# Performance work log

Hardware: AMD Instinct MI355X
Metric: run time of the kernel (lower is better)

The kernel has to match this reference:

```python
"""Two-layer hybrid decoder trunk (causal).

Even layers: one combined input projection whose columns are split between
  (A) stick-breaking attention, 8 heads x 64 (no softmax, no positions, strictly causal)
  (B) multi-scale causal pooling, 4 channel groups x 128 (windows 2/4/8/16)
  outputs concatenated -> one output projection.
Odd layers: (C) S5-style block-diagonal complex linear state-space layer
  (64 groups of 16 channels, 64 complex states per group) + GELU + GLU.
Every layer then cross-attends (4 heads) into 256 memory tokens and applies a
gated MLP with a width-3 causal depthwise convolution after the up-projection.
Pre-RMSNorm before every sub-layer, plain residual adds, final RMSNorm.

Inputs:  x (BATCH, SEQ, D_MODEL), mem (BATCH, 256, D_MODEL), parameters.
Output:  (BATCH, SEQ, D_MODEL).
"""
import math
import jax
import jax.numpy as jnp
from jax import lax

D_MODEL = 1024
BATCH = 16
SEQ = 2048
DEPTH = 2

N_EVEN = (DEPTH + 1) // 2
N_ODD = DEPTH // 2
SB_HEADS = 8
SB_HEAD_DIM = 64
SB_WIDTH = SB_HEADS * SB_HEAD_DIM
QUERY_BLOCK = 128
POOL_WINDOWS = (2, 4, 8, 16)
POOL_WIDTH = D_MODEL - SB_WIDTH
POOL_GROUP = POOL_WIDTH // len(POOL_WINDOWS)
AB_IN_WIDTH = 3 * SB_WIDTH + POOL_WIDTH
SSM_WIDTH = D_MODEL
SSM_GROUP = 16
SSM_GROUPS = SSM_WIDTH // SSM_GROUP
SSM_STATE = 64
DT_MIN = 1e-3
DT_MAX = 1e-1
MEM_LEN = 256
XA_HEADS = 4
XA_HEAD_DIM = D_MODEL // XA_HEADS
D_FF = 2816
CONV_WIDTH = 3
EPS = 1e-6


def rmsnorm(x, g):
    xf = x.astype(jnp.float32)
    xf = xf * lax.rsqrt(jnp.mean(xf * xf, axis=-1, keepdims=True) + EPS)
    return (xf * g.astype(jnp.float32)).astype(x.dtype)


def stick_breaking_attention(q, k, v):
    """q, k, v: (B, S, H, dh) -> (B, S, H, dh).
    A[t,s] = beta[t,s] * prod_{s<j<t} (1 - beta[t,j]), beta = sigmoid(q.k/sqrt(dh)), s < t."""
    seq = q.shape[1]
    scale = q.shape[-1] ** -0.5
    outs = []
    for t0 in range(0, seq, QUERY_BLOCK):
        t1 = t0 + QUERY_BLOCK
        z = jnp.einsum('bqhd,bkhd->bhqk', q[:, t0:t1], k[:, :t1]).astype(jnp.float32) * scale
        causal = jnp.arange(t1)[None, :] < (t0 + jnp.arange(QUERY_BLOCK))[:, None]
        log_beta = jax.nn.log_sigmoid(z)
        log_keep = jnp.where(causal, log_beta - z, 0.0)
        after = lax.cumsum(log_keep, axis=3, reverse=True) - log_keep
        w = jnp.where(causal, jnp.exp(log_beta + after), 0.0)
        outs.append(jnp.einsum('bhqk,bkhd->bqhd', w.astype(v.dtype), v[:, :t1]))
    return jnp.concatenate(outs, axis=1)


def multiscale_pool(u, w_grp, scale):
    """u: (B, S, POOL_WIDTH). Group g: trailing-window mean over POOL_WINDOWS[g]
    positions minus the token, then per-group linear map and per-channel scale."""
    bsz, seq, _ = u.shape
    ug = u.astype(jnp.float32).reshape(bsz, seq, len(POOL_WINDOWS), POOL_GROUP)
    cs = jnp.concatenate([jnp.zeros_like(ug[:, :1]), jnp.cumsum(ug, axis=1)], axis=1)
    t = jnp.arange(seq)
    pooled = []
    for g, win in enumerate(POOL_WINDOWS):
        cs_g = cs[:, :, g]
        lo = jnp.maximum(t + 1 - win, 0)
        cnt = jnp.minimum(t + 1, win).astype(jnp.float32)[None, :, None]
        mean = (cs_g[:, 1:] - cs_g[:, lo]) / cnt
        pooled.append(mean - ug[:, :, g])
    p = jnp.stack(pooled, axis=2)
    y = jnp.einsum('bsgc,gcd->bsgd', p, w_grp.astype(jnp.float32)).reshape(bsz, seq, POOL_WIDTH)
    return (y * scale.astype(jnp.float32)).astype(u.dtype)


def _complex_linear_combine(left, right):
    a1r, a1i, b1r, b1i = left
    a2r, a2i, b2r, b2i = right
    ar = a1r * a2r - a1i * a2i
    ai = a1r * a2i + a1i * a2r
    br = a2r * b1r - a2i * b1i + b2r
    bi = a2r * b1i + a2i * b1r + b2i
    return (ar, ai, br, bi)


def s5_ssm(u, lam_re, lam_im, log_dt, b_re, b_im, c_re, c_im, d_skip):
    """u: (B, S, SSM_WIDTH). Each group of 16 channels drives a 64-dim complex
    diagonal state (MIMO). ZOH discretisation; h_t = Lbar h_{t-1} + Bbar u_t;
    y = Re(C h) + D u. Returns float32 (B, S, SSM_WIDTH)."""
    bsz, seq, _ = u.shape
    f32 = jnp.float32
    uf = u.astype(f32)
    ug = uf.reshape(bsz, seq, SSM_GROUPS, SSM_GROUP)
    lam_re = lam_re.astype(f32)
    lam_im = lam_im.astype(f32)
    dt = jnp.exp(log_dt.astype(f32))[:, None]
    mag = jnp.exp(lam_re * dt)
    ang = lam_im * dt
    lb_re = mag * jnp.cos(ang)
    lb_im = mag * jnp.sin(ang)
    n_re = lb_re - 1.0
    den = lam_re * lam_re + lam_im * lam_im
    coef_re = (n_re * lam_re + lb_im * lam_im) / den
    coef_im = (lb_im * lam_re - n_re * lam_im) / den
    b_re = b_re.astype(f32)
    b_im = b_im.astype(f32)
    bb_re = coef_re[..., None] * b_re - coef_im[..., None] * b_im
    bb_im = coef_re[..., None] * b_im + coef_im[..., None] * b_re
    bu_re = jnp.einsum('bsgc,gpc->bsgp', ug, bb_re)
    bu_im = jnp.einsum('bsgc,gpc->bsgp', ug, bb_im)
    a_re = jnp.broadcast_to(lb_re, (1, seq) + lb_re.shape)
    a_im = jnp.broadcast_to(lb_im, (1, seq) + lb_im.shape)
    _, _, h_re, h_im = lax.associative_scan(
        _complex_linear_combine, (a_re, a_im, bu_re, bu_im), axis=1)
    y = (jnp.einsum('bsgp,gcp->bsgc', h_re, c_re.astype(f32))
         - jnp.einsum('bsgp,gcp->bsgc', h_im, c_im.astype(f32)))
    return y.reshape(bsz, seq, SSM_WIDTH) + d_skip.astype(f32) * uf


def memory_cross_attention(h, mem_n, w_q, w_kv, w_o):
    """h: (B, S, D), mem_n: (B, M, D) -> (B, S, D); 4-head softmax attention into memory."""
    bsz, seq, _ = h.shape
    m = mem_n.shape[1]
    q = (h @ w_q).reshape(bsz, seq, XA_HEADS, XA_HEAD_DIM)
    k, v = jnp.split(mem_n @ w_kv, 2, axis=-1)
    k = k.reshape(bsz, m, XA_HEADS, XA_HEAD_DIM)
    v = v.reshape(bsz, m, XA_HEADS, XA_HEAD_DIM)
    scores = jnp.einsum('bshd,bmhd->bhsm', q, k).astype(jnp.float32) * (XA_HEAD_DIM ** -0.5)
    p = jax.nn.softmax(scores, axis=-1).astype(v.dtype)
    o = jnp.einsum('bhsm,bmhd->bshd', p, v).reshape(bsz, seq, D_MODEL)
    return o @ w_o


def conv_gated_mlp(h, w_up, conv_w, conv_b, w_down):
    """Up-projection -> causal depthwise conv (3 taps) -> SiLU gate -> down-projection."""
    up = h @ w_up
    seq = up.shape[1]
    padded = jnp.pad(up, ((0, 0), (CONV_WIDTH - 1, 0), (0, 0)))
    conv = conv_b
    for i in range(CONV_WIDTH):
        conv = conv + conv_w[i] * padded[:, i:i + seq]
    val, gate = jnp.split(conv, 2, axis=-1)
    return (jax.nn.silu(gate) * val) @ w_down


def setup_inputs(seed: int = 0) -> dict:
    key = jax.random.key(seed)
    ks = iter(jax.random.split(key, 40))

    def nrm(shape, fan_in):
        return jax.random.normal(next(ks), shape, jnp.float32) * (fan_in ** -0.5)

    def gain(shape):
        return 1.0 + 0.02 * jax.random.normal(next(ks), shape, jnp.float32)

    n_arange = jnp.arange(SSM_STATE, dtype=jnp.float32)
    return {
        "x": jax.random.normal(next(ks), (BATCH, SEQ, D_MODEL), jnp.float32),
        "mem": jax.random.normal(next(ks), (BATCH, MEM_LEN, D_MODEL), jnp.float32),
        "norm_mix": gain((DEPTH, D_MODEL)),
        "norm_xattn": gain((DEPTH, D_MODEL)),
        "norm_ffn": gain((DEPTH, D_MODEL)),
        "norm_mem": gain((D_MODEL,)),
        "norm_final": gain((D_MODEL,)),
        "ab_w_in": nrm((N_EVEN, D_MODEL, AB_IN_WIDTH), D_MODEL),
        "pool_w": nrm((N_EVEN, len(POOL_WINDOWS), POOL_GROUP, POOL_GROUP), POOL_GROUP),
        "pool_scale": gain((N_EVEN, POOL_WIDTH)),
        "ab_w_out": nrm((N_EVEN, SB_WIDTH + POOL_WIDTH, D_MODEL), SB_WIDTH + POOL_WIDTH),
        "ssm_w_in": nrm((N_ODD, D_MODEL, SSM_WIDTH), D_MODEL),
        "ssm_lam_re": -0.5 + 0.01 * jax.random.normal(next(ks), (N_ODD, SSM_GROUPS, SSM_STATE), jnp.float32),
        "ssm_lam_im": math.pi * n_arange + 0.01 * jax.random.normal(next(ks), (N_ODD, SSM_GROUPS, SSM_STATE), jnp.float32),
        "ssm_log_dt": jax.random.uniform(next(ks), (N_ODD, SSM_GROUPS), jnp.float32,
                                         math.log(DT_MIN), math.log(DT_MAX)),
        "ssm_b_re": nrm((N_ODD, SSM_GROUPS, SSM_STATE, SSM_GROUP), 2 * SSM_GROUP),
        "ssm_b_im": nrm((N_ODD, SSM_GROUPS, SSM_STATE, SSM_GROUP), 2 * SSM_GROUP),
        "ssm_c_re": nrm((N_ODD, SSM_GROUPS, SSM_GROUP, SSM_STATE), SSM_STATE),
        "ssm_c_im": nrm((N_ODD, SSM_GROUPS, SSM_GROUP, SSM_STATE), SSM_STATE),
        "ssm_d": jax.random.normal(next(ks), (N_ODD, SSM_WIDTH), jnp.float32),
        "ssm_w_glu": nrm((N_ODD, SSM_WIDTH, 2 * D_MODEL), SSM_WIDTH),
        "xa_w_q": nrm((DEPTH, D_MODEL, D_MODEL), D_MODEL),
        "xa_w_kv": nrm((DEPTH, D_MODEL, 2 * D_MODEL), D_MODEL),
        "xa_w_o": nrm((DEPTH, D_MODEL, D_MODEL), D_MODEL),
        "ffn_w_up": nrm((DEPTH, D_MODEL, 2 * D_FF), D_MODEL),
        "ffn_conv_w": nrm((DEPTH, CONV_WIDTH, 2 * D_FF), CONV_WIDTH),
        "ffn_conv_b": 0.01 * jax.random.normal(next(ks), (DEPTH, 2 * D_FF), jnp.float32),
        "ffn_w_down": nrm((DEPTH, D_FF, D_MODEL), D_FF),
    }


def reference(x, mem, norm_mix, norm_xattn, norm_ffn, norm_mem, norm_final,
              ab_w_in, pool_w, pool_scale, ab_w_out,
              ssm_w_in, ssm_lam_re, ssm_lam_im, ssm_log_dt, ssm_b_re, ssm_b_im,
              ssm_c_re, ssm_c_im, ssm_d, ssm_w_glu,
              xa_w_q, xa_w_kv, xa_w_o,
              ffn_w_up, ffn_conv_w, ffn_conv_b, ffn_w_down):
    bsz, seq, _ = x.shape
    mem_n = rmsnorm(mem, norm_mem)
    for layer in range(DEPTH):
        h = rmsnorm(x, norm_mix[layer])
        if layer % 2 == 0:
            e = layer // 2
            proj = h @ ab_w_in[e]
            q, k, v, u = jnp.split(proj, [SB_WIDTH, 2 * SB_WIDTH, 3 * SB_WIDTH], axis=-1)
            q = q.reshape(bsz, seq, SB_HEADS, SB_HEAD_DIM)
            k = k.reshape(bsz, seq, SB_HEADS, SB_HEAD_DIM)
            v = v.reshape(bsz, seq, SB_HEADS, SB_HEAD_DIM)
            a_out = stick_breaking_attention(q, k, v).reshape(bsz, seq, SB_WIDTH)
            p_out = multiscale_pool(u, pool_w[e], pool_scale[e])
            mix = jnp.concatenate([a_out, p_out], axis=-1) @ ab_w_out[e]
        else:
            o = layer // 2
            u = h @ ssm_w_in[o]
            y = s5_ssm(u, ssm_lam_re[o], ssm_lam_im[o], ssm_log_dt[o], ssm_b_re[o],
                       ssm_b_im[o], ssm_c_re[o], ssm_c_im[o], ssm_d[o])
            glu = jax.nn.gelu(y).astype(x.dtype) @ ssm_w_glu[o]
            val, gate = jnp.split(glu, 2, axis=-1)
            mix = val * jax.nn.sigmoid(gate)
        x = x + mix
        x = x + memory_cross_attention(rmsnorm(x, norm_xattn[layer]), mem_n,
                                       xa_w_q[layer], xa_w_kv[layer], xa_w_o[layer])
        x = x + conv_gated_mlp(rmsnorm(x, norm_ffn[layer]), ffn_w_up[layer],
                               ffn_conv_w[layer], ffn_conv_b[layer], ffn_w_down[layer])
    return rmsnorm(x, norm_final)
```

## Files before the change

### kernel.hip

```cpp
#include <hip/hip_runtime.h>
#include <hip/hip_cooperative_groups.h>
#include <cstdio>
#include <cstdint>
namespace cg = cooperative_groups;

#ifndef MK_MULTI_LAUNCH
#define MK_MULTI_LAUNCH 0
#endif

#define LAS __attribute__((address_space(3)))
typedef unsigned short bf16_t;
typedef short bf16x8 __attribute__((ext_vector_type(8)));
typedef short s16x4 __attribute__((ext_vector_type(4)));
typedef float f32x4 __attribute__((ext_vector_type(4)));
typedef float f32x16 __attribute__((ext_vector_type(16)));
typedef unsigned u32x4 __attribute__((ext_vector_type(4)));
typedef unsigned u32x2 __attribute__((ext_vector_type(2)));

constexpr int MTOK = 32768, DM = 1024, SEQ = 2048, NBATCH = 16, DFF = 2816, DFF2 = 5632, MEMTOK = 4096;
constexpr int MHALF = 16384;
constexpr float EPS = 1e-6f;
constexpr float LOG2E = 1.4426950408889634f, LN2 = 0.6931471805599453f;

constexpr size_t MiB = 1u << 20;
// ... 645 lines not shown
    bf16_t* We = Wend + (size_t)g * 256 * 512;
    for (int idx = tid; idx < 256 * 64; idx += 512) {
        const int j = idx >> 6, k8 = (idx & 63) * 8; float v[8];
        if (j < 128) { const int p = j & 63, im = j >> 6, s = k8 >> 4, ci = k8 & 15; const float lr = Lre[(31 - s) * 64 + p], li = Lim[(31 - s) * 64 + p];
#pragma unroll
            for (int e = 0; e < 8; ++e) { const float br = Bre[p * 16 + ci + e], bi = Bim[p * 16 + ci + e]; v[e] = im ? (lr * bi + li * br) : (lr * br - li * bi); }
        } else {
#pragma unroll
            for (int e = 0; e < 8; ++e) v[e] = 0.f;
        }
        u32x4 w; w.x = cvt_pk_bf16(v[0], v[1]); w.y = cvt_pk_bf16(v[2], v[3]); w.z = cvt_pk_bf16(v[4], v[5]); w.w = cvt_pk_bf16(v[6], v[7]);
        *(u32x4*)(We + (size_t)j * 512 + k8) = w;
    }
    __syncthreads();
}


template <int W> __device__ __forceinline__ u32x4 pool_item(const bf16_t* up, int t) {
    const int cnt = (t + 1 < W) ? t + 1 : W;
    u32x4 v[W];
#pragma unroll
    for (int i = 0; i < W; ++i) v[i] = (i < cnt) ? *(const u32x4*)(up - (size_t)i * 1536) : (u32x4){0u, 0u, 0u, 0u};
    float s[8];
#pragma unroll
    for (int j = 0; j < 8; ++j) s[j] = 0.f;
#pragma unroll
    for (int i = 0; i < W; ++i) { s[0] += bflo(v[i].x); s[1] += bfhi(v[i].x); s[2] += bflo(v[i].y); s[3] += bfhi(v[i].y); s[4] += bflo(v[i].z); s[5] += bfhi(v[i].z); s[6] += bflo(v[i].w); s[7] += bfhi(v[i].w); }
    const float inv = 1.0f / (float)cnt;
    u32x4 w; w.x = cvt_pk_bf16(s[0] * inv - bflo(v[0].x), s[1] * inv - bfhi(v[0].x)); w.y = cvt_pk_bf16(s[2] * inv - bflo(v[0].y), s[3] * inv - bfhi(v[0].y));
    w.z = cvt_pk_bf16(s[4] * inv - bflo(v[0].z), s[5] * inv - bfhi(v[0].z)); w.w = cvt_pk_bf16(s[6] * inv - bflo(v[0].w), s[7] * inv - bfhi(v[0].w));
    return w;
}

__device__ __forceinline__ void bf8_to_f(const u32x4 v, float (&f)[8]) { f[0] = bflo(v.x); f[1] = bfhi(v.x); f[2] = bflo(v.y); f[3] = bfhi(v.y); f[4] = bflo(v.z); f[5] = bfhi(v.z); f[6] = bflo(v.w); f[7] = bfhi(v.w); }
template <int W> __device__ __forceinline__ void pool_segment(const bf16_t* up, bf16_t* op, int t0) {
    float s[8];
#pragma unroll
    for (int j = 0; j < 8; ++j) s[j] = 0.f;
#pragma unroll
    for (int i = 1; i < W; ++i) {
        u32x4 v = (u32x4){0u, 0u, 0u, 0u};
        if (t0 - i >= 0) v = *(const u32x4*)(up - (size_t)i * 1536);
        float f[8]; bf8_to_f(v, f);
#pragma unroll
        for (int j = 0; j < 8; ++j) s[j] += f[j];
    }
#pragma unroll 4
    for (int r = 0; r < 32; ++r) {
        const int t = t0 + r;
        const u32x4 vc = *(const u32x4*)(up + (size_t)r * 1536);
        u32x4 vo = (u32x4){0u, 0u, 0u, 0u};
        if (t - (W - 1) >= 0) vo = *(const u32x4*)(up + (size_t)(r - (W - 1)) * 1536);
        float fc[8], fo[8]; bf8_to_f(vc, fc); bf8_to_f(vo, fo);
        const float inv = 1.0f / (float)((t + 1 < W) ? t + 1 : W);
        float o[8];
#pragma unroll
        for (int j = 0; j < 8; ++j) { s[j] += fc[j]; o[j] = s[j] * inv - fc[j]; s[j] -= fo[j]; }
        u32x4 w; w.x = cvt_pk_bf16(o[0], o[1]); w.y = cvt_pk_bf16(o[2], o[3]); w.z = cvt_pk_bf16(o[4], o[5]); w.w = cvt_pk_bf16(o[6], o[7]);
        *(u32x4*)(op + (size_t)r * DM) = w;
    }
}

__device__ __forceinline__ int crow(int r, int hi) { return (r & 3) + 8 * (r >> 2) + 4 * hi; }
__device__ __forceinline__ void sb_attn_task(const bf16_t* __restrict__ QKU, const bf16_t* __restrict__ VT, bf16_t* __restrict__ CAT, int b, int h, int qb, int lane) {
    const int r32 = lane & 31, hi = lane >> 5;
    const size_t tok0 = (size_t)b * SEQ; const int q0 = qb * 32;
    const bf16_t* qp = QKU + (tok0 + q0 + r32) * 1536 + h * 64 + 8 * hi;
    bf16x8 qf[4];
#pragma unroll
    for (int j = 0; j < 4; ++j) qf[j] = *(const bf16x8*)(qp + 16 * j);
    const bf16_t* kp = QKU + (tok0 + r32) * 1536 + 512 + h * 64 + 8 * hi;
    const bf16_t* vp = VT + (size_t)(h * 64 + r32) * VT_LD + tok0 + 4 * hi;
    f32x16 o0, o1;
#pragma unroll
    for (int r = 0; r < 16; ++r) { o0[r] = 0.f; o1[r] = 0.f; }
    float carry = 1.0f;
    bf16x8 kf[4]; s16x4 va[2][4]; bf16x8 k1[4]; s16x4 v1[2][4];
#define SB_LOAD(KF, VA, K0) do { const int k0_ = (K0); \
        _Pragma("unroll") for (int j = 0; j < 4; ++j) KF[j] = *(const bf16x8*)(kp + (size_t)k0_ * 1536 + 16 * j); \
        _Pragma("unroll") for (int dh = 0; dh < 2; ++dh) _Pragma("unroll") for (int c = 0; c < 4; ++c) VA[dh][c] = *(const s16x4*)(vp + (size_t)dh * 32 * VT_LD + k0_ + 8 * c); } while (0)
    asm volatile("s_waitcnt vmcnt(0)" ::: "memory");
    SB_LOAD(kf, va, q0);
    SB_LOAD(k1, v1, qb > 0 ? q0 - 32 : q0);
    for (int kt = qb; kt >= 0; --kt) {
        bf16x8 kn[4]; s16x4 vn[2][4];
        SB_LOAD(kn, vn, kt >= 2 ? (kt - 2) * 32 : 0);
        f32x16 s;
#pragma unroll
        for (int r = 0; r < 16; ++r) s[r] = 0.f;
#pragma unroll
        for (int j = 0; j < 4; ++j) s = __builtin_amdgcn_mfma_f32_32x32x16_bf16(kf[j], qf[j], s, 0, 0, 0);
        const bool diag = (kt == qb);
        float omb[16], bt[16];
#pragma unroll
        for (int r = 0; r < 16; ++r) {
            const float z2 = fminf(s[r] * (0.125f * LOG2E), 100.0f);
            const float e = fexp2(z2);
            const float ob = frcp(1.0f + e);
            const bool valid = !diag || (crow(r, hi) < r32);
            omb[r] = valid ? ob : 1.0f; bt[r] = valid ? e * ob : 0.0f;
        }
        float gp[4], pg[4];
#pragma unroll
        for (int g = 0; g < 4; ++g) { gp[g] = (omb[4 * g] * omb[4 * g + 1]) * (omb[4 * g + 2] * omb[4 * g + 3]); pg[g] = partner32(gp[g], hi); }
        float tp[4];
        tp[3] = 1.0f; tp[2] = gp[3] * pg[3]; tp[1] = tp[2] * (gp[2] * pg[2]); tp[0] = tp[1] * (gp[1] * pg[1]);
        const float total = tp[0] * (gp[0] * pg[0]);
        float w[16];
#pragma unroll
        for (int g = 0; g < 4; ++g) {
            const float base = carry * tp[g] * (hi ? 1.0f : pg[g]);
            const float a3 = base, a2 = a3 * omb[4 * g + 3], a1 = a2 * omb[4 * g + 2], a0 = a1 * omb[4 * g + 1];
            w[4 * g + 3] = bt[4 * g + 3] * a3;
            w[4 * g + 2] = bt[4 * g + 2] * a2;
            w[4 * g + 1] = bt[4 * g + 1] * a1;
            w[4 * g + 0] = bt[4 * g + 0] * a0;
        }
        carry *= total;
        u32x4 p0, p1;
        p0.x = cvt_pk_bf16(w[0], w[1]); p0.y = cvt_pk_bf16(w[2], w[3]); p0.z = cvt_pk_bf16(w[4], w[5]); p0.w = cvt_pk_bf16(w[6], w[7]);
        p1.x = cvt_pk_bf16(w[8], w[9]); p1.y = cvt_pk_bf16(w[10], w[11]); p1.z = cvt_pk_bf16(w[12], w[13]); p1.w = cvt_pk_bf16(w[14], w[15]);
        const bf16x8 pb0 = __builtin_bit_cast(bf16x8, p0), pb1 = __builtin_bit_cast(bf16x8, p1);
#define VA8(dh, c) (bf16x8){va[dh][c][0], va[dh][c][1], va[dh][c][2], va[dh][c][3], va[dh][(c) + 1][0], va[dh][(c) + 1][1], va[dh][(c) + 1][2], va[dh][(c) + 1][3]}
        const bf16x8 a00 = VA8(0, 0), a02 = VA8(0, 2), a10 = VA8(1, 0), a12 = VA8(1, 2);
#undef VA8
        o0 = __builtin_amdgcn_mfma_f32_32x32x16_bf16(a00, pb0, o0, 0, 0, 0);
        o0 = __builtin_amdgcn_mfma_f32_32x32x16_bf16(a02, pb1, o0, 0, 0, 0);
        o1 = __builtin_amdgcn_mfma_f32_32x32x16_bf16(a10, pb0, o1, 0, 0, 0);
        o1 = __builtin_amdgcn_mfma_f32_32x32x16_bf16(a12, pb1, o1, 0, 0, 0);
        __builtin_amdgcn_sched_barrier(0);
        asm volatile("s_nop 15\n\ts_nop 15\n\ts_nop 15\n\ts_nop 15\n\ts_nop 15" ::: "memory");
        asm volatile("" :: "v"(a00), "v"(a02), "v"(a10), "v"(a12), "v"(pb0), "v"(pb1), "v"(kf[0]), "v"(kf[1]), "v"(kf[2]), "v"(kf[3]));
        __builtin_amdgcn_sched_barrier(0);
        if (__all(carry == 0.0f)) break;
#pragma unroll
        for (int j = 0; j < 4; ++j) { kf[j] = k1[j]; k1[j] = kn[j]; }
#pragma unroll
        for (int dh = 0; dh < 2; ++dh)
#pragma unroll
            for (int c = 0; c < 4; ++c) { va[dh][c] = v1[dh][c]; v1[dh][c] = vn[dh][c]; }
    }
#undef SB_LOAD
    bf16_t* op = CAT + (tok0 + q0 + r32) * DM + h * 64 + 4 * hi;
#pragma unroll
    for (int g = 0; g < 4; ++g) {
        u32x2 w0, w1;
        w0.x = cvt_pk_bf16(o0[4 * g], o0[4 * g + 1]); w0.y = cvt_pk_bf16(o0[4 * g + 2], o0[4 * g + 3]);
        w1.x = cvt_pk_bf16(o1[4 * g], o1[4 * g + 1]); w1.y = cvt_pk_bf16(o1[4 * g + 2], o1[4 * g + 3]);
        *(u32x2*)(op + 8 * g) = w0; *(u32x2*)(op + 32 + 8 * g) = w1;
    }
}


constexpr int SBK_PITCH = 144, SBV_PITCH = 80, SBK_BYTES = 32 * SBK_PITCH, SBV_BYTES = 64 * SBV_PITCH, SB_BUF = SBK_BYTES + SBV_BYTES;
__device__ __forceinline__ void sb_attn_block(const bf16_t* __restrict__ QKU, const bf16_t* __restrict__ VT, bf16_t* __restrict__ CAT, int b, int h, int qb0,
                                              LAS unsigned char* lds, int tid, int wave, int lane) {
    const int r32 = lane & 31, hi = lane >> 5;
    const size_t tok0 = (size_t)b * SEQ; const int qb = qb0 + wave, q0 = qb * 32;
    const bf16_t* qp = QKU + (tok0 + q0 + r32) * 1536 + h * 64 + 8 * hi;
    bf16x8 qf[4];
#pragma unroll
    for (int j = 0; j < 4; ++j) qf[j] = *(const bf16x8*)(qp + 16 * j);
    f32x16 o0, o1;
#pragma unroll
    for (int r = 0; r < 16; ++r) { o0[r] = 0.f; o1[r] = 0.f; }
    float carry = 1.0f; bool done = false;
    LAS unsigned* flg = (LAS unsigned*)(lds + 2 * SB_BUF);
    const bool isk = tid < 256; const int t2 = tid & 255;
    const bf16_t* gsrc = isk ? QKU + (tok0 + (t2 >> 3)) * 1536 + 512 + h * 64 + (t2 & 7) * 8
                             : VT + (size_t)(h * 64 + (t2 >> 2)) * VT_LD + tok0 + (t2 & 3) * 8;
    const size_t gstep = isk ? (size_t)32 * 1536 : (size_t)32;
    const int ldst = isk ? (t2 >> 3) * SBK_PITCH + (t2 & 7) * 16 : SBK_BYTES + (t2 >> 2) * SBV_PITCH + (t2 & 3) * 16;
    const int ktop = qb0 + 7;
    u32x4 stg = *(const u32x4*)(gsrc + (size_t)ktop * gstep);
    *(LAS u32x4*)(lds + (ktop & 1) * SB_BUF + ldst) = stg;
    __syncthreads();
    for (int kt = ktop; kt >= 0; --kt) {
        if (kt > 0) stg = *(const u32x4*)(gsrc + (size_t)(kt - 1) * gstep);
        LAS unsigned char* kb = lds + (kt & 1) * SB_BUF; LAS unsigned char* vb = kb + SBK_BYTES;
        if (kt <= qb && !done) {
            bf16x8 kf[4]; s16x4 va[2][4];
#pragma unroll
            for (int j = 0; j < 4; ++j) kf[j] = *(const LAS bf16x8*)(kb + r32 * SBK_PITCH + (16 * j + 8 * hi) * 2);
#pragma unroll
            for (int dh = 0; dh < 2; ++dh)
#pragma unroll
                for (int c = 0; c < 4; ++c) va[dh][c] = *(const LAS s16x4*)(vb + (dh * 32 + r32) * SBV_PITCH + (8 * c + 4 * hi) * 2);
            f32x16 s;
#pragma unroll
            for (int r = 0; r < 16; ++r) s[r] = 0.f;
#pragma unroll
            for (int j = 0; j < 4; ++j) s = __builtin_amdgcn_mfma_f32_32x32x16_bf16(kf[j], qf[j], s, 0, 0, 0);
            const bool diag = (kt == qb);
            float omb[16], bt[16];
#pragma unroll
            for (int r = 0; r < 16; ++r) {
                const float z2 = fminf(s[r] * (0.125f * LOG2E), 100.0f);
                const float e = fexp2(z2);
                const float ob = frcp(1.0f + e);
                const bool valid = !diag || (crow(r, hi) < r32);
                omb[r] = valid ? ob : 1.0f; bt[r] = valid ? e * ob : 0.0f;
            }
            float gp[4], pg[4];
#pragma unroll
            for (int g = 0; g < 4; ++g) { gp[g] = (omb[4 * g] * omb[4 * g + 1]) * (omb[4 * g + 2] * omb[4 * g + 3]); pg[g] = partner32(gp[g], hi); }
            float tp[4];
            tp[3] = 1.0f; tp[2] = gp[3] * pg[3]; tp[1] = tp[2] * (gp[2] * pg[2]); tp[0] = tp[1] * (gp[1] * pg[1]);
            const float total = tp[0] * (gp[0] * pg[0]);
            float w[16];
#pragma unroll
            for (int g = 0; g < 4; ++g) {
                const float base = carry * tp[g] * (hi ? 1.0f : pg[g]);
                const float a3 = base, a2 = a3 * omb[4 * g + 3], a1 = a2 * omb[4 * g + 2], a0 = a1 * omb[4 * g + 1];
                w[4 * g + 3] = bt[4 * g + 3] * a3; w[4 * g + 2] = bt[4 * g + 2] * a2; w[4 * g + 1] = bt[4 * g + 1] * a1; w[4 * g + 0] = bt[4 * g + 0] * a0;
            }
            carry *= total;
            u32x4 p0, p1;
            p0.x = cvt_pk_bf16(w[0], w[1]); p0.y = cvt_pk_bf16(w[2], w[3]); p0.z = cvt_pk_bf16(w[4], w[5]); p0.w = cvt_pk_bf16(w[6], w[7]);
            p1.x = cvt_pk_bf16(w[8], w[9]); p1.y = cvt_pk_bf16(w[10], w[11]); p1.z = cvt_pk_bf16(w[12], w[13]); p1.w = cvt_pk_bf16(w[14], w[15]);
            const bf16x8 pb0 = __builtin_bit_cast(bf16x8, p0), pb1 = __builtin_bit_cast(bf16x8, p1);
#define VA8(dh, c) (bf16x8){va[dh][c][0], va[dh][c][1], va[dh][c][2], va[dh][c][3], va[dh][(c) + 1][0], va[dh][(c) + 1][1], va[dh][(c) + 1][2], va[dh][(c) + 1][3]}
            const bf16x8 a00 = VA8(0, 0), a02 = VA8(0, 2), a10 = VA8(1, 0), a12 = VA8(1, 2);
#undef VA8
            o0 = __builtin_amdgcn_mfma_f32_32x32x16_bf16(a00, pb0, o0, 0, 0, 0);
            o0 = __builtin_amdgcn_mfma_f32_32x32x16_bf16(a02, pb1, o0, 0, 0, 0);
            o1 = __builtin_amdgcn_mfma_f32_32x32x16_bf16(a10, pb0, o1, 0, 0, 0);
            o1 = __builtin_amdgcn_mfma_f32_32x32x16_bf16(a12, pb1, o1, 0, 0, 0);
            __builtin_amdgcn_sched_barrier(0);
            asm volatile("s_nop 15\n\ts_nop 15\n\ts_nop 15\n\ts_nop 15\n\ts_nop 15" ::: "memory");
            asm volatile("" :: "v"(a00), "v"(a02), "v"(a10), "v"(a12), "v"(pb0), "v"(pb1), "v"(kf[0]), "v"(kf[1]), "v"(kf[2]), "v"(kf[3]));
            __builtin_amdgcn_sched_barrier(0);
            if (__all(carry == 0.0f) || kt == 0) done = true;
        }
        if (kt > 0) *(LAS u32x4*)(lds + ((kt - 1) & 1) * SB_BUF + ldst) = stg;
        if (lane == 0) flg[(kt & 1) * 8 + wave] = done ? 1u : 0u;
        __syncthreads();
        const u32x4 f0 = *(const LAS u32x4*)(flg + (kt & 1) * 8), f1 = *(const LAS u32x4*)(flg + (kt & 1) * 8 + 4);
        if ((f0.x & f0.y & f0.z & f0.w & f1.x & f1.y & f1.z & f1.w) != 0u) break;
    }
    bf16_t* op = CAT + (tok0 + q0 + r32) * DM + h * 64 + 4 * hi;
#pragma unroll
    for (int g = 0; g < 4; ++g) {
        u32x2 w0, w1;
        w0.x = cvt_pk_bf16(o0[4 * g], o0[4 * g + 1]); w0.y = cvt_pk_bf16(o0[4 * g + 2], o0[4 * g + 3]);
        w1.x = cvt_pk_bf16(o1[4 * g], o1[4 * g + 1]); w1.y = cvt_pk_bf16(o1[4 * g + 2], o1[4 * g + 3]);
        *(u32x2*)(op + 8 * g) = w0; *(u32x2*)(op + 32 + 8 * g) = w1;
    }
    __syncthreads();
}


#define XB_TMO      128
#define XB_XCNT(j)  (256  + 64 * (j))
#define XB_XSUB(j)  (1280 + 64 * (j))
#define XB_XGEN(j)  (2304 + 64 * (j))
#define XB_TOP      3328
#define XB_TOPGEN   3392
#define XCD_BAR_WORDS 3456
#define XB_SPIN_CAP (1u << 22)
__device__ __forceinline__ unsigned xb_ld(unsigned* p)              { return __hip_atomic_load(p, __ATOMIC_RELAXED, __HIP_MEMORY_SCOPE_AGENT); }
__device__ __forceinline__ unsigned xb_add(unsigned* p, unsigned v) { return __hip_atomic_fetch_add(p, v, __ATOMIC_RELAXED, __HIP_MEMORY_SCOPE_AGENT); }
__device__ __forceinline__ unsigned xb_xcc_id() { return (unsigned)__builtin_amdgcn_s_getreg((3 << 11) | 20) & 0xFu; }
#define XB_SPIN(cond, bar) do { unsigned _sp = 0; while (cond) { __builtin_amdgcn_s_sleep(1); \
    if ((++_sp & 255u) == 0u) { if (xb_ld(&(bar)[XB_TMO])) break; if (_sp > XB_SPIN_CAP) { atomicAdd(&(bar)[XB_TMO], 1u); break; } } } } while (0)
__device__ __forceinline__ void xcd_barrier_complete(unsigned* bar, unsigned x, unsigned G, unsigned& nloc, unsigned& nx) {
    unsigned sum, cnt, mine, sp = 0u;
    for (;;) {
        sum = 0u; cnt = 0u; mine = 0u;
#pragma unroll
        for (unsigned j = 0; j < 16; ++j) { const unsigned c = xb_ld(&bar[XB_XCNT(j)]); sum += c; cnt += (c > 0u) ? 1u : 0u; mine = (j == x) ? c : mine; }
        if (sum == G) break;
        __builtin_amdgcn_s_sleep(1);
        if ((++sp & 255u) == 0u) { if (xb_ld(&bar[XB_TMO])) break; if (sp > XB_SPIN_CAP) { atomicAdd(&bar[XB_TMO], 1u); break; } }
    }
    nloc = mine > 0u ? mine : 1u; nx = cnt > 0u ? cnt : 1u;
}
__device__ __forceinline__ void xcd_barrier(unsigned* bar, volatile LAS unsigned* st, bool leader, unsigned G) {
    asm volatile("s_waitcnt vmcnt(0)" ::: "memory");
    __syncthreads();
    if (leader) {
        const unsigned x = xb_xcc_id();
        __builtin_amdgcn_s_waitcnt(0);
        unsigned nloc = st[0], nx = st[1];
        if (nloc == 0u) { xcd_barrier_complete(bar, x, G, nloc, nx); st[0] = nloc; st[1] = nx; }
        const unsigned old = xb_add(&bar[XB_XSUB(x)], 1u);
        const unsigned gen = old / nloc;
        if (old + 1u == (gen + 1u) * nloc) {
            __builtin_amdgcn_fence(__ATOMIC_RELEASE, "agent");
            asm volatile("s_waitcnt vmcnt(0)" ::: "memory");
            const unsigned og = xb_add(&bar[XB_TOP], 1u);
            const unsigned tg = og / nx;
            if (og + 1u == (tg + 1u) * nx) xb_add(&bar[XB_TOPGEN], 1u);
            else XB_SPIN(xb_ld(&bar[XB_TOPGEN]) == tg, bar);
            __builtin_amdgcn_fence(__ATOMIC_ACQUIRE, "agent");
            xb_add(&bar[XB_XGEN(x)], 1u);
            asm volatile("s_waitcnt vmcnt(0)" ::: "memory");
        } else {
            XB_SPIN(xb_ld(&bar[XB_XGEN(x)]) == gen, bar);
            __builtin_amdgcn_fence(__ATOMIC_ACQUIRE, "agent");
            asm volatile("s_waitcnt vmcnt(0)" ::: "memory");
        }
    }
    __syncthreads();
}

__global__ void __launch_bounds__(512) mega_fwd(Args a) {
    __builtin_assume(__builtin_amdgcn_workitem_id_y() == 0); __builtin_assume(__builtin_amdgcn_workitem_id_z() == 0);
    extern __shared__ __attribute__((aligned(16))) unsigned char lds_raw[];
    LAS unsigned char* lds = (LAS unsigned char*)lds_raw;
    LAS unsigned char* xl = lds + XL_OFF;
    cg::grid_group grid = cg::this_grid();
#if !MK_MULTI_LAUNCH
    {
        volatile LAS unsigned* st = (volatile LAS unsigned*)(lds + XBST_OFF);
        if (threadIdx.x == 0) { st[0] = 0u; st[1] = 0u; KArgs ap0 = kargs(); xb_add(&((unsigned*)ap0->ws)[XB_XCNT(xb_xcc_id())], 1u); }
        if (a.ph_lo < 0) grid.sync();
        __syncthreads();
    }
#endif
#if MK_MULTI_LAUNCH
    const int lo = a.ph_lo, hi = a.ph_hi;
    int ph = 0;
#endif
#define PH_VARS int tid = threadIdx.x; asm volatile("" : "+v"(tid)); const int lane = tid & 63, wave = __builtin_amdgcn_readfirstlane(tid >> 6); int G_ = gridDim.x, bid_ = blockIdx.x; asm volatile("" : "+s"(G_), "+s"(bid_)); const int G = G_, bid = bid_; \
    const int gw = bid * 8 + wave, NGW = G * 8, gt = bid * 512 + tid, NGT = G * 512; (void)lane; (void)gw; (void)NGW; (void)gt; (void)NGT; KArgs ap = kargs(); unsigned char* ws = ap->ws; float* X = ap->out; float* SSQ = (float*)(ws + WS_SSQ); bf16_t* XB = (bf16_t*)(ws + WS_XB); bf16_t* MEMN = (bf16_t*)(ws + WS_MEMN); (void)X; (void)SSQ; (void)XB; (void)MEMN;
#if MK_MULTI_LAUNCH
#define PHASE_ON (ph >= lo && ph < hi)
#define PHASE_END do { if (ph >= lo && ph + 1 < hi) grid.sync(); ++ph; } while (0)
#define LOCAL_SEAM PHASE_END
#else
#define PHASE_ON (true)
#define LOCAL_SEAM do { asm volatile("s_waitcnt vmcnt(0)" ::: "memory"); __syncthreads(); { int tl = threadIdx.x; asm volatile("" : "+v"(tl)); \
    if (tl == 0) { __builtin_amdgcn_fence(__ATOMIC_ACQUIRE, "agent"); asm volatile("s_waitcnt vmcnt(0)" ::: "memory"); } } __syncthreads(); } while (0)
#define PHASE_END do { KArgs apb = kargs(); int tb = threadIdx.x; asm volatile("" : "+v"(tb)); int Gb = gridDim.x; asm volatile("" : "+s"(Gb)); \
    xcd_barrier((unsigned*)apb->ws, (volatile LAS unsigned*)(lds + XBST_OFF), tb == 0, (unsigned)Gb); } while (0)
#endif

    if (PHASE_ON) { PH_VARS
        if (bid < 64) ssm_tables(ap, bid, lds, (bf16_t*)(ws + WS_TG), (bf16_t*)(ws + WS_WEND));
        LAS float* scr = (LAS float*)(lds + wave * 16384);
        const bool weighted = (G > 64);
        const int n_tw = weighted ? 64 * 8 : 0, n_nw = weighted ? (G - 64) * 8 : G * 8;
        const int spw = weighted ? 4 : 1, S = n_nw * spw + n_tw;
        const bool is_tw = weighted && bid < 64;
        const int slot0 = is_tw ? n_nw * spw + gw : (weighted ? (gw - 512) * 4 : gw), nslot = is_tw ? 1 : spw;
        if (!is_tw) {
            const int nb_ = weighted ? G - 64 : G, b_ = weighted ? bid - 64 : bid;
            for (int it = b_ + wave * nb_; it < 256; it += nb_ * 8) {
                const int g = it >> 6, cb = (it >> 2) & 15, nb = it & 3;
                const float* pw = ap->in[8] + (size_t)(g * 128 + cb * 8) * 128; const float* sc = ap->in[9] + g * 128;
                const float* wo = ap->in[10] + (size_t)(512 + g * 128) * 1024 + nb * 256 + lane * 4;
                f32x4 acc8[8];
#pragma unroll
                for (int j = 0; j < 8; ++j) acc8[j] = (f32x4){0.f, 0.f, 0.f, 0.f};
#pragma unroll 8
                for (int d = 0; d < 128; ++d) {
                    const f32x4 wv = *(const f32x4*)(wo + (size_t)d * 1024); const float sd = sc[d];
#pragma unroll
                    for (int j = 0; j < 8; ++j) acc8[j] += wv * (pw[j * 128 + d] * sd);
                }
                bf16_t* D = (bf16_t*)(ws + WS_WOUT) + (size_t)(nb * 256 + lane * 4) * 1024 + 512 + g * 128 + cb * 8;
#pragma unroll
                for (int e = 0; e < 4; ++e) {
                    u32x4 w; w.x = cvt_pk_bf16(acc8[0][e], acc8[1][e]); w.y = cvt_pk_bf16(acc8[2][e], acc8[3][e]); w.z = cvt_pk_bf16(acc8[4][e], acc8[5][e]); w.w = cvt_pk_bf16(acc8[6][e], acc8[7][e]);
                    *(u32x4*)(D + (size_t)e * 1024) = w;
                }
            }
        }
        {
            float tv[32]; TItem cur, nxt; bool have = false, have_next = false;
            int sl = 0, it = slot0;
            auto decode = [&](int item, TItem& t) -> bool {
                int r = item; const float* W = nullptr; const float* gk = nullptr; int N = 0; bf16_t* D = nullptr; int ldt = 0, mode = 0; bool found = false;
#define TJOB(Wp, Kk, Nn, Dp, Ld, Md, Gp) if (!found) { const int cnt = ((Kk) / 64) * ((Nn) / 32); if (r < cnt) { W = (Wp); N = (Nn); D = (bf16_t*)(Dp); ldt = (Ld); mode = (Md); gk = (Gp); found = true; } else r -= cnt; }
                TJOB(ap->in[7], 1024, 2048, ws + WS_WIN, 1024, 1, nullptr)
            TJOB(ap->in[10], 512, 1024, ws + WS_WOUT, 1024, 0, nullptr)
            TJOB(ap->in[11], 1024, 1024, ws + WS_WSSM, 1024, 0, ap->in[2] + 1024)
            TJOB(ap->in[20], 1024, 2048, ws + WS_WGLU, 1024, 2, nullptr)
#pragma unroll
            for (int l = 0; l < 2; ++l) {
                unsigned char* lb = ws + WS_LAYER + l * LAYER_STRIDE;
                TJOB(ap->in[22] + (size_t)l * 1024 * 2048, 1024, 2048, lb + LO_WKV, 1024, 0, nullptr)
                TJOB(ap->in[23] + (size_t)l * 1024 * 1024, 1024, 1024, lb + LO_WO, 1024, 0, nullptr)
                TJOB(ap->in[24] + (size_t)l * 1024 * DFF2, 1024, DFF2, lb + LO_WUP, 1024, 3, ap->in[4] + l * 1024)
                TJOB(ap->in[27] + (size_t)l * DFF * 1024, DFF, 1024, lb + LO_WDN, DFF, 0, nullptr)
            }
#undef TJOB
                if (!found) return false;
                const int nblk = N / 32, kb = r / nblk, nb = r % nblk, n0 = nb * 32;
                int drow0 = n0;
                if (mode == 1) drow0 = (n0 < 1024) ? n0 : (n0 < 1536 ? n0 + 512 : n0 - 512);
                else if (mode == 2) drow0 = (n0 < 1024) ? (256 * (n0 >> 7) + (n0 & 127)) : (256 * ((n0 - 1024) >> 7) + 128 + ((n0 - 1024) & 127));
                else if (mode == 3) drow0 = (n0 < DFF) ? (256 * (n0 >> 7) + (n0 & 127)) : (256 * ((n0 - DFF) >> 7) + 128 + ((n0 - DFF) & 127));
                t.W = W; t.gk = gk; t.D = D; t.N = N; t.ldt = ldt; t.drow0 = drow0; t.k0 = kb * 64; t.n0 = n0; return true;
            };
            auto advance = [&](TItem& t) -> bool {
                while (sl < nslot) { if (decode(it, t)) { it += S; return true; } ++sl; it = slot0 + sl; }
                return false;
            };
            have = advance(cur);
            if (have) titem_load(tv, cur, lane);
            while (have) {
                titem_to_lds(tv, scr, lane);
// ... 241 lines not shown
```

Baseline: 2.392 ms.

## Preload a window of stick-breaking K/V tiles into LDS and drop per-tile block barriers

The attention block no longer streams K/V tiles through a double buffer with a __syncthreads and a done-flag vote per key tile. It now preloads up to 14 of the most recent tiles into LDS in one pass. Each wave then walks its own key range independently and stops early on its own when the carry underflows. Tiles older than the window are read straight from global memory. This removes block-wide synchronisation and lets waves finish at different times, at the cost of higher LDS use, a burst of up-front loads held in registers, and uncoalesced global reads for far tiles.

```diff
diff --git a/kernel.hip b/kernel.hip
--- a/kernel.hip
+++ b/kernel.hip
@@ -821,91 +821,100 @@
 }
 
 
-constexpr int SBK_PITCH = 144, SBV_PITCH = 80, SBK_BYTES = 32 * SBK_PITCH, SBV_BYTES = 64 * SBV_PITCH, SB_BUF = SBK_BYTES + SBV_BYTES;
+constexpr int SBK_PITCH = 144, SBV_PITCH = 80, SBK_BYTES = 32 * SBK_PITCH, SBV_BYTES = 64 * SBV_PITCH, SB_TILE = SBK_BYTES + SBV_BYTES, SB_WIN = 14;
+static_assert(SB_WIN * SB_TILE <= XBST_OFF, "attention LDS window must stay below the grid barrier's LDS words");
 __device__ __forceinline__ void sb_attn_block(const bf16_t* __restrict__ QKU, const bf16_t* __restrict__ VT, bf16_t* __restrict__ CAT, int b, int h, int qb0,
                                               LAS unsigned char* lds, int tid, int wave, int lane) {
     const int r32 = lane & 31, hi = lane >> 5;
     const size_t tok0 = (size_t)b * SEQ; const int qb = qb0 + wave, q0 = qb * 32;
+    const int lo = (qb0 >= 6) ? qb0 - 6 : 0, ntile = qb0 + 8 - lo;
+    {
+        const bool isk = tid < 256; const int t2 = tid & 255;
+        const bf16_t* gsrc = isk ? QKU + (tok0 + (t2 >> 3)) * 1536 + 512 + h * 64 + (t2 & 7) * 8
+                                 : VT + (size_t)(h * 64 + (t2 >> 2)) * VT_LD + tok0 + (t2 & 3) * 8;
+        const size_t gstep = isk ? (size_t)32 * 1536 : (size_t)32;
+        const int ldst = isk ? (t2 >> 3) * SBK_PITCH + (t2 & 7) * 16 : SBK_BYTES + (t2 >> 2) * SBV_PITCH + (t2 & 3) * 16;
+        u32x4 stg[SB_WIN];
+#pragma unroll
+        for (int i = 0; i < SB_WIN; ++i) if (i < ntile) stg[i] = *(const u32x4*)(gsrc + (size_t)(lo + i) * gstep);
+#pragma unroll
+        for (int i = 0; i < SB_WIN; ++i) if (i < ntile) *(LAS u32x4*)(lds + i * SB_TILE + ldst) = stg[i];
+    }
     const bf16_t* qp = QKU + (tok0 + q0 + r32) * 1536 + h * 64 + 8 * hi;
     bf16x8 qf[4];
 #pragma unroll
     for (int j = 0; j < 4; ++j) qf[j] = *(const bf16x8*)(qp + 16 * j);
+    const bf16_t* kp = QKU + (tok0 + r32) * 1536 + 512 + h * 64 + 8 * hi;
+    const bf16_t* vp = VT + (size_t)(h * 64 + r32) * VT_LD + tok0 + 4 * hi;
     f32x16 o0, o1;
 #pragma unroll
     for (int r = 0; r < 16; ++r) { o0[r] = 0.f; o1[r] = 0.f; }
-    float carry = 1.0f; bool done = false;
-    LAS unsigned* flg = (LAS unsigned*)(lds + 2 * SB_BUF);
-    const bool isk = tid < 256; const int t2 = tid & 255;
-    const bf16_t* gsrc = isk ? QKU + (tok0 + (t2 >> 3)) * 1536 + 512 + h * 64 + (t2 & 7) * 8
-                             : VT + (size_t)(h * 64 + (t2 >> 2)) * VT_LD + tok0 + (t2 & 3) * 8;
-    const size_t gstep = isk ? (size_t)32 * 1536 : (size_t)32;
-    const int ldst = isk ? (t2 >> 3) * SBK_PITCH + (t2 & 7) * 16 : SBK_BYTES + (t2 >> 2) * SBV_PITCH + (t2 & 3) * 16;
-    const int ktop = qb0 + 7;
-    u32x4 stg = *(const u32x4*)(gsrc + (size_t)ktop * gstep);
-    *(LAS u32x4*)(lds + (ktop & 1) * SB_BUF + ldst) = stg;
+    float carry = 1.0f;
     __syncthreads();
-    for (int kt = ktop; kt >= 0; --kt) {
-        if (kt > 0) stg = *(const u32x4*)(gsrc + (size_t)(kt - 1) * gstep);
-        LAS unsigned char* kb = lds + (kt & 1) * SB_BUF; LAS unsigned char* vb = kb + SBK_BYTES;
-        if (kt <= qb && !done) {
-            bf16x8 kf[4]; s16x4 va[2][4];
+    for (int kt = qb; kt >= 0; --kt) {
+        bf16x8 kf[4]; s16x4 va[2][4];
+        if (kt >= lo) {
+            LAS unsigned char* kb = lds + (kt - lo) * SB_TILE; LAS unsigned char* vb = kb + SBK_BYTES;
 #pragma unroll
             for (int j = 0; j < 4; ++j) kf[j] = *(const LAS bf16x8*)(kb + r32 * SBK_PITCH + (16 * j + 8 * hi) * 2);
 #pragma unroll
             for (int dh = 0; dh < 2; ++dh)
 #pragma unroll
                 for (int c = 0; c < 4; ++c) va[dh][c] = *(const LAS s16x4*)(vb + (dh * 32 + r32) * SBV_PITCH + (8 * c + 4 * hi) * 2);
-            f32x16 s;
-#pragma unroll
-            for (int r = 0; r < 16; ++r) s[r] = 0.f;
-#pragma unroll
-            for (int j = 0; j < 4; ++j) s = __builtin_amdgcn_mfma_f32_32x32x16_bf16(kf[j], qf[j], s, 0, 0, 0);
-            const bool diag = (kt == qb);
-            float omb[16], bt[16];
-#pragma unroll
-            for (int r = 0; r < 16; ++r) {
-                const float z2 = fminf(s[r] * (0.125f * LOG2E), 100.0f);
-                const float e = fexp2(z2);
-                const float ob = frcp(1.0f + e);
-                const bool valid = !diag || (crow(r, hi) < r32);
-                omb[r] = valid ? ob : 1.0f; bt[r] = valid ? e * ob : 0.0f;
-            }
-            float gp[4], pg[4];
-#pragma unroll
-            for (int g = 0; g < 4; ++g) { gp[g] = (omb[4 * g] * omb[4 * g + 1]) * (omb[4 * g + 2] * omb[4 * g + 3]); pg[g] = partner32(gp[g], hi); }
-            float tp[4];
-            tp[3] = 1.0f; tp[2] = gp[3] * pg[3]; tp[1] = tp[2] * (gp[2] * pg[2]); tp[0] = tp[1] * (gp[1] * pg[1]);
-            const float total = tp[0] * (gp[0] * pg[0]);
-            float w[16];
-#pragma unroll
-            for (int g = 0; g < 4; ++g) {
-                const float base = carry * tp[g] * (hi ? 1.0f : pg[g]);
-                const float a3 = base, a2 = a3 * omb[4 * g + 3], a1 = a2 * omb[4 * g + 2], a0 = a1 * omb[4 * g + 1];
-                w[4 * g + 3] = bt[4 * g + 3] * a3; w[4 * g + 2] = bt[4 * g + 2] * a2; w[4 * g + 1] = bt[4 * g + 1] * a1; w[4 * g + 0] = bt[4 * g + 0] * a0;
-            }
-            carry *= total;
-            u32x4 p0, p1;
-            p0.x = cvt_pk_bf16(w[0], w[1]); p0.y = cvt_pk_bf16(w[2], w[3]); p0.z = cvt_pk_bf16(w[4], w[5]); p0.w = cvt_pk_bf16(w[6], w[7]);
-            p1.x = cvt_pk_bf16(w[8], w[9]); p1.y = cvt_pk_bf16(w[10], w[11]); p1.z = cvt_pk_bf16(w[12], w[13]); p1.w = cvt_pk_bf16(w[14], w[15]);
-            const bf16x8 pb0 = __builtin_bit_cast(bf16x8, p0), pb1 = __builtin_bit_cast(bf16x8, p1);
+        } else {
+            const int k0 = kt * 32;
+#pragma unroll
+            for (int j = 0; j < 4; ++j) kf[j] = *(const bf16x8*)(kp + (size_t)k0 * 1536 + 16 * j);
+#pragma unroll
+            for (int dh = 0; dh < 2; ++dh)
+#pragma unroll
+                for (int c = 0; c < 4; ++c) va[dh][c] = *(const s16x4*)(vp + (size_t)dh * 32 * VT_LD + k0 + 8 * c);
+        }
+        f32x16 s;
+#pragma unroll
+        for (int r = 0; r < 16; ++r) s[r] = 0.f;
+#pragma unroll
+        for (int j = 0; j < 4; ++j) s = __builtin_amdgcn_mfma_f32_32x32x16_bf16(kf[j], qf[j], s, 0, 0, 0);
+        const bool diag = (kt == qb);
+        float omb[16], bt[16];
+#pragma unroll
+        for (int r = 0; r < 16; ++r) {
+            const float z2 = fminf(s[r] * (0.125f * LOG2E), 100.0f);
+            const float e = fexp2(z2);
+            const float ob = frcp(1.0f + e);
+            const bool valid = !diag || (crow(r, hi) < r32);
+            omb[r] = valid ? ob : 1.0f; bt[r] = valid ? e * ob : 0.0f;
+        }
+        float gp[4], pg[4];
+#pragma unroll
+        for (int g = 0; g < 4; ++g) { gp[g] = (omb[4 * g] * omb[4 * g + 1]) * (omb[4 * g + 2] * omb[4 * g + 3]); pg[g] = partner32(gp[g], hi); }
+        float tp[4];
+        tp[3] = 1.0f; tp[2] = gp[3] * pg[3]; tp[1] = tp[2] * (gp[2] * pg[2]); tp[0] = tp[1] * (gp[1] * pg[1]);
+        const float total = tp[0] * (gp[0] * pg[0]);
+        float w[16];
+#pragma unroll
+        for (int g = 0; g < 4; ++g) {
+            const float base = carry * tp[g] * (hi ? 1.0f : pg[g]);
+            const float a3 = base, a2 = a3 * omb[4 * g + 3], a1 = a2 * omb[4 * g + 2], a0 = a1 * omb[4 * g + 1];
+            w[4 * g + 3] = bt[4 * g + 3] * a3; w[4 * g + 2] = bt[4 * g + 2] * a2; w[4 * g + 1] = bt[4 * g + 1] * a1; w[4 * g + 0] = bt[4 * g + 0] * a0;
+        }
+        carry *= total;
+        u32x4 p0, p1;
+        p0.x = cvt_pk_bf16(w[0], w[1]); p0.y = cvt_pk_bf16(w[2], w[3]); p0.z = cvt_pk_bf16(w[4], w[5]); p0.w = cvt_pk_bf16(w[6], w[7]);
+        p1.x = cvt_pk_bf16(w[8], w[9]); p1.y = cvt_pk_bf16(w[10], w[11]); p1.z = cvt_pk_bf16(w[12], w[13]); p1.w = cvt_pk_bf16(w[14], w[15]);
+        const bf16x8 pb0 = __builtin_bit_cast(bf16x8, p0), pb1 = __builtin_bit_cast(bf16x8, p1);
 #define VA8(dh, c) (bf16x8){va[dh][c][0], va[dh][c][1], va[dh][c][2], va[dh][c][3], va[dh][(c) + 1][0], va[dh][(c) + 1][1], va[dh][(c) + 1][2], va[dh][(c) + 1][3]}
-            const bf16x8 a00 = VA8(0, 0), a02 = VA8(0, 2), a10 = VA8(1, 0), a12 = VA8(1, 2);
+        const bf16x8 a00 = VA8(0, 0), a02 = VA8(0, 2), a10 = VA8(1, 0), a12 = VA8(1, 2);
 #undef VA8
-            o0 = __builtin_amdgcn_mfma_f32_32x32x16_bf16(a00, pb0, o0, 0, 0, 0);
-            o0 = __builtin_amdgcn_mfma_f32_32x32x16_bf16(a02, pb1, o0, 0, 0, 0);
-            o1 = __builtin_amdgcn_mfma_f32_32x32x16_bf16(a10, pb0, o1, 0, 0, 0);
-            o1 = __builtin_amdgcn_mfma_f32_32x32x16_bf16(a12, pb1, o1, 0, 0, 0);
-            __builtin_amdgcn_sched_barrier(0);
-            asm volatile("s_nop 15\n\ts_nop 15\n\ts_nop 15\n\ts_nop 15\n\ts_nop 15" ::: "memory");
-            asm volatile("" :: "v"(a00), "v"(a02), "v"(a10), "v"(a12), "v"(pb0), "v"(pb1), "v"(kf[0]), "v"(kf[1]), "v"(kf[2]), "v"(kf[3]));
-            __builtin_amdgcn_sched_barrier(0);
-            if (__all(carry == 0.0f) || kt == 0) done = true;
-        }
-        if (kt > 0) *(LAS u32x4*)(lds + ((kt - 1) & 1) * SB_BUF + ldst) = stg;
-        if (lane == 0) flg[(kt & 1) * 8 + wave] = done ? 1u : 0u;
-        __syncthreads();
-        const u32x4 f0 = *(const LAS u32x4*)(flg + (kt & 1) * 8), f1 = *(const LAS u32x4*)(flg + (kt & 1) * 8 + 4);
-        if ((f0.x & f0.y & f0.z & f0.w & f1.x & f1.y & f1.z & f1.w) != 0u) break;
+        o0 = __builtin_amdgcn_mfma_f32_32x32x16_bf16(a00, pb0, o0, 0, 0, 0);
+        o0 = __builtin_amdgcn_mfma_f32_32x32x16_bf16(a02, pb1, o0, 0, 0, 0);
+        o1 = __builtin_amdgcn_mfma_f32_32x32x16_bf16(a10, pb0, o1, 0, 0, 0);
+        o1 = __builtin_amdgcn_mfma_f32_32x32x16_bf16(a12, pb1, o1, 0, 0, 0);
+        __builtin_amdgcn_sched_barrier(0);
+        asm volatile("s_nop 15\n\ts_nop 15\n\ts_nop 15\n\ts_nop 15\n\ts_nop 15" ::: "memory");
+        asm volatile("" :: "v"(a00), "v"(a02), "v"(a10), "v"(a12), "v"(pb0), "v"(pb1), "v"(kf[0]), "v"(kf[1]), "v"(kf[2]), "v"(kf[3]));
+        __builtin_amdgcn_sched_barrier(0);
+        if (__all(carry == 0.0f)) break;
     }
     bf16_t* op = CAT + (tok0 + q0 + r32) * DM + h * 64 + 4 * hi;
 #pragma unroll
@@ -917,7 +926,6 @@
     }
     __syncthreads();
 }
-
 
 #define XB_TMO      128
 #define XB_XCNT(j)  (256  + 64 * (j))
```

After: 2.392 ms. About the same (-0.0%).
